# Performance work log

Measured on AMD Instinct MI355X. Metric: run time of the kernel, lower is better.

The kernel has to match this reference:

```python
import jax, jax.numpy as jnp
from jax import lax

D_MODEL = 1024
BATCH = 2
SEQ = 16384
DEPTH = 1
DEC_BATCH = 32
DEC_SEQ = 16
PAST_LEN = 2048

CHUNK = 64
Q_BLOCK = 128
EPS = 1e-6
ROPE_BASE = 10000.0
MLA_HEADS = 8
MLA_NOPE = 64
MLA_ROPE = 32
MLA_QK = MLA_NOPE + MLA_ROPE
MLA_V = 64
MLA_Q_RANK = 256
MLA_KV_RANK = 128
MLA_OUT = MLA_HEADS * MLA_V
RET_HEADS = 4
RET_DK = 128
RET_DV = 128
RET_OUT = RET_HEADS * RET_DV
D_MIX = MLA_OUT + RET_OUT
O_KV = MLA_Q_RANK
O_KR = O_KV + MLA_KV_RANK
O_RQ = O_KR + MLA_ROPE
O_RK = O_RQ + RET_HEADS * RET_DK
O_RV = O_RK + RET_HEADS * RET_DK
O_RG = O_RV + RET_OUT
IN_COLS = O_RG + RET_OUT
MEM_TOKENS = 256
MEM_HEADS = 4
MEM_DH = D_MODEL // MEM_HEADS
D_FF = 2816
CONV_W = 3


def rmsnorm(x, g):
    xf = x.astype(jnp.float32)
    y = xf * lax.rsqrt(jnp.mean(xf * xf, axis=-1, keepdims=True) + EPS)
    return (y * g.astype(jnp.float32)).astype(x.dtype)


def rope(x, pos, inv_freq):
    ang = pos.astype(jnp.float32)[:, None] * inv_freq[None, :]
    cos = jnp.cos(ang)[None, :, None, :]
    sin = jnp.sin(ang)[None, :, None, :]
    x1, x2 = jnp.split(x.astype(jnp.float32), 2, axis=-1)
    return jnp.concatenate([x1 * cos - x2 * sin, x2 * cos + x1 * sin], -1).astype(x.dtype)


def mla_freqs():
    return 1.0 / (ROPE_BASE ** (jnp.arange(0, MLA_ROPE, 2, dtype=jnp.float32) / MLA_ROPE))


def ret_freqs():
    return 1.0 / (ROPE_BASE ** jnp.linspace(0.0, 1.0, RET_DK // 2, dtype=jnp.float32))


def retention_log_decay():
    return jnp.log(1.0 - 2.0 ** (-5.0 - jnp.arange(RET_HEADS, dtype=jnp.float32)))


def mla_attend(q, pos_q, k, v, pos_k):
    s = jnp.einsum('bqhd,bkhd->bhqk', q, k).astype(jnp.float32) * (MLA_QK ** -0.5)
    allowed = (pos_k[None, :] // CHUNK) <= (pos_q[:, None] // CHUNK)
    s = jnp.where(allowed[None, None], s, -1e30)
    p = jax.nn.softmax(s, axis=-1).astype(v.dtype)
    return jnp.einsum('bhqk,bkhd->bqhd', p, v)


def retention_chunk(s_prev, q, k, v, log_g):
    L = q.shape[1]
    qf, kf, vf = q.astype(jnp.float32), k.astype(jnp.float32), v.astype(jnp.float32)
    idx = jnp.arange(L, dtype=jnp.float32)
    diff = idx[:, None] - idx[None, :]
    dmask = jnp.where(diff >= 0, jnp.exp(log_g[:, None, None] * jnp.maximum(diff, 0.0)), 0.0)
    inner = jnp.einsum('blhd,bmhd->bhlm', qf, kf) * dmask[None]
    o = jnp.einsum('bhlm,bmhe->blhe', inner, vf)
    q_dec = jnp.exp(log_g[None, :] * (idx[:, None] + 1.0))
    o = o + jnp.einsum('blhd,bhde->blhe', qf * q_dec[None, :, :, None], s_prev)
    k_dec = jnp.exp(log_g[None, :] * (L - 1.0 - idx)[:, None])
    s_new = jnp.exp(log_g * L)[None, :, None, None] * s_prev + jnp.einsum('blhd,blhe->bhde', kf * k_dec[None, :, :, None], vf)
    return s_new, o


def head_layernorm(o, g):
    mu = jnp.mean(o, axis=-1, keepdims=True)
    var = jnp.mean(jnp.square(o - mu), axis=-1, keepdims=True)
    y = (o - mu) * lax.rsqrt(var + EPS)
    return y.reshape(o.shape[0], o.shape[1], -1) * g.astype(jnp.float32)


def mem_kv(mem, mem_norm_g, w_ck, w_cv):
    m = rmsnorm(mem, mem_norm_g)
    return jnp.einsum('bmd,dhe->bmhe', m, w_ck), jnp.einsum('bmd,dhe->bmhe', m, w_cv)


def mem_attend(h, mk, mv, w_cq, w_co):
    b, t, _ = h.shape
    q = jnp.einsum('btd,dhe->bthe', h, w_cq)
    s = jnp.einsum('bthe,bmhe->bhtm', q, mk).astype(jnp.float32) * (MEM_DH ** -0.5)
    p = jax.nn.softmax(s, axis=-1).astype(mv.dtype)
    o = jnp.einsum('bhtm,bmhe->bthe', p, mv).reshape(b, t, MEM_HEADS * MEM_DH)
    return jnp.einsum('btc,cd->btd', o, w_co)


def conv_ffn(h, buf, w_up, conv_w, conv_b, w_down):
    t = h.shape[1]
    u = jnp.einsum('btd,df->btf', h, w_up)
    ext = jnp.concatenate([buf.astype(u.dtype), u], axis=1)
    c = conv_b + conv_w[0] * ext[:, 0:t]
    for j in range(1, CONV_W):
        c = c + conv_w[j] * ext[:, j:j + t]
    a, g = jnp.split(c, 2, axis=-1)
    y = jnp.einsum('btf,fd->btd', jax.nn.silu(a) * g, w_down)
    return y, ext[:, -(CONV_W - 1):]


def trunk_layer(x, pos, past_ckv, past_kr, ret_s0, mk, mv, conv_buf, w, is_prompt):
    b, t, _ = x.shape
    dt = x.dtype
    h = rmsnorm(x, w['norm_mix_g'])
    z = jnp.einsum('btd,dc->btc', h, w['w_in'])
    mf = mla_freqs()
    cq = rmsnorm(z[..., :O_KV], w['q_norm_g'])
    q = jnp.einsum('btr,rhd->bthd', cq, w['w_uq'])
    q = jnp.concatenate([q[..., :MLA_NOPE], rope(q[..., MLA_NOPE:], pos, mf)], -1)
    ckv = rmsnorm(z[..., O_KV:O_KR], w['kv_norm_g'])
    kr = rope(z[..., O_KR:O_RQ][:, :, None, :], pos, mf)[:, :, 0, :]
    if past_ckv is None:
        ckv_all, kr_all, pos_k = ckv, kr, pos
    else:
        ckv_all = jnp.concatenate([past_ckv.astype(dt), ckv], axis=1)
        kr_all = jnp.concatenate([past_kr.astype(dt), kr], axis=1)
        pos_k = jnp.arange(ckv_all.shape[1], dtype=jnp.int32)
    k_nope = jnp.einsum('bnr,rhd->bnhd', ckv_all, w['w_uk'])
    k = jnp.concatenate([k_nope, jnp.broadcast_to(kr_all[:, :, None, :], k_nope.shape[:3] + (MLA_ROPE,))], -1)
    v = jnp.einsum('bnr,rhd->bnhd', ckv_all, w['w_uv'])
    if is_prompt:
        nb = t // Q_BLOCK
        qb = q.reshape(b, nb, Q_BLOCK, MLA_HEADS, MLA_QK).transpose(1, 0, 2, 3, 4)
        pb = pos.reshape(nb, Q_BLOCK)
        ob = lax.map(lambda a: mla_attend(a[0], a[1], k, v, pos_k), (qb, pb))
        o_mla = ob.transpose(1, 0, 2, 3, 4).reshape(b, t, MLA_OUT)
    else:
        o_mla = mla_attend(q, pos, k, v, pos_k).reshape(b, t, MLA_OUT)
    rf = ret_freqs()
    rq = rope(z[..., O_RQ:O_RK].reshape(b, t, RET_HEADS, RET_DK), pos, rf)
    rk = rope(z[..., O_RK:O_RV].reshape(b, t, RET_HEADS, RET_DK), pos, rf) * (RET_DK ** -0.5)
    rv = z[..., O_RV:O_RG].reshape(b, t, RET_HEADS, RET_DV)
    log_g = retention_log_decay()
    s0 = ret_s0.astype(jnp.float32)
    if is_prompt:
        nc = t // CHUNK
        to_chunks = lambda a: a.reshape(b, nc, CHUNK, a.shape[2], a.shape[3]).transpose(1, 0, 2, 3, 4)
        s_fin, oc = lax.scan(lambda s, xs: retention_chunk(s, xs[0], xs[1], xs[2], log_g), s0,
                             (to_chunks(rq), to_chunks(rk), to_chunks(rv)))
        o_ret = oc.transpose(1, 0, 2, 3, 4).reshape(b, t, RET_HEADS, RET_DV)
    else:
        s_fin, o_ret = retention_chunk(s0, rq, rk, rv, log_g)
    o_ret = head_layernorm(o_ret, w['ret_gn_g']) * jax.nn.silu(z[..., O_RG:].astype(jnp.float32))
    mixed = jnp.concatenate([o_mla, o_ret.astype(dt)], axis=-1)
    x = x + jnp.einsum('btc,cd->btd', mixed, w['w_o'])
    x = x + mem_attend(rmsnorm(x, w['norm_mem_g']), mk, mv, w['w_cq'], w['w_co'])
    y, new_buf = conv_ffn(rmsnorm(x, w['norm_ffn_g']), conv_buf, w['w_up'], w['conv_w'], w['conv_b'], w['w_down'])
    x = x + y
    return x, ckv, kr, s_fin.astype(dt), new_buf


def setup_inputs(seed: int = 0) -> dict:
    key = jax.random.key(seed)
    ks = jax.random.split(key, 40)
    ctr = iter(range(40))
    f32 = jnp.float32
    L = DEPTH

    def nrm(shape, scale):
        return jax.random.normal(ks[next(ctr)], shape, f32) * scale

    def gain(shape):
        return 1.0 + nrm(shape, 0.02)

    return {
        'x_prompt': nrm((BATCH, SEQ, D_MODEL), 1.0),
        'x_sample': nrm((DEC_BATCH, DEC_SEQ, D_MODEL), 1.0),
        'cache_mla_ckv': nrm((L, DEC_BATCH, PAST_LEN, MLA_KV_RANK), 1.0),
        'cache_mla_krope': nrm((L, DEC_BATCH, PAST_LEN, MLA_ROPE), 1.0),
        'state_ret': nrm((L, DEC_BATCH, RET_HEADS, RET_DK, RET_DV), 0.3),
        'state_ffn_conv': nrm((L, DEC_BATCH, CONV_W - 1, 2 * D_FF), 1.0),
        'cache_mem_k': nrm((L, DEC_BATCH, MEM_TOKENS, MEM_HEADS, MEM_DH), 1.0),
        'cache_mem_v': nrm((L, DEC_BATCH, MEM_TOKENS, MEM_HEADS, MEM_DH), 1.0),
        'mem_prompt': nrm((BATCH, MEM_TOKENS, D_MODEL), 1.0),
        'norm_mix_g': gain((L, D_MODEL)),
        'w_in': nrm((L, D_MODEL, IN_COLS), D_MODEL ** -0.5),
        'q_norm_g': gain((L, MLA_Q_RANK)),
        'kv_norm_g': gain((L, MLA_KV_RANK)),
        'w_uq': nrm((L, MLA_Q_RANK, MLA_HEADS, MLA_QK), MLA_Q_RANK ** -0.5),
        'w_uk': nrm((L, MLA_KV_RANK, MLA_HEADS, MLA_NOPE), MLA_KV_RANK ** -0.5),
        'w_uv': nrm((L, MLA_KV_RANK, MLA_HEADS, MLA_V), MLA_KV_RANK ** -0.5),
        'ret_gn_g': gain((L, RET_OUT)),
        'w_o': nrm((L, D_MIX, D_MODEL), D_MIX ** -0.5),
        'norm_mem_g': gain((L, D_MODEL)),
        'mem_norm_g': gain((L, D_MODEL)),
        'w_cq': nrm((L, D_MODEL, MEM_HEADS, MEM_DH), D_MODEL ** -0.5),
        'w_ck': nrm((L, D_MODEL, MEM_HEADS, MEM_DH), D_MODEL ** -0.5),
        'w_cv': nrm((L, D_MODEL, MEM_HEADS, MEM_DH), D_MODEL ** -0.5),
        'w_co': nrm((L, MEM_HEADS * MEM_DH, D_MODEL), (MEM_HEADS * MEM_DH) ** -0.5),
        'norm_ffn_g': gain((L, D_MODEL)),
        'w_up': nrm((L, D_MODEL, 2 * D_FF), D_MODEL ** -0.5),
        'conv_w': nrm((L, CONV_W, 2 * D_FF), CONV_W ** -0.5),
        'conv_b': nrm((L, 2 * D_FF), 0.02),
        'w_down': nrm((L, D_FF, D_MODEL), D_FF ** -0.5),
        'final_norm_g': gain((D_MODEL,)),
    }


def reference(x_prompt, x_sample, cache_mla_ckv, cache_mla_krope, state_ret, state_ffn_conv,
              cache_mem_k, cache_mem_v, mem_prompt, norm_mix_g, w_in, q_norm_g, kv_norm_g,
              w_uq, w_uk, w_uv, ret_gn_g, w_o, norm_mem_g, mem_norm_g, w_cq, w_ck, w_cv, w_co,
              norm_ffn_g, w_up, conv_w, conv_b, w_down, final_norm_g):
    bp, tp, _ = x_prompt.shape
    ts = x_sample.shape[1]
    past = cache_mla_ckv.shape[2]
    pos_p = jnp.arange(tp, dtype=jnp.int32)
    pos_s = past + jnp.arange(ts, dtype=jnp.int32)
    hp, hs = x_prompt, x_sample
    p_ckv, p_kr, p_ret, p_conv, p_mk, p_mv = [], [], [], [], [], []
    s_ckv, s_kr, s_ret, s_conv = [], [], [], []
    for l in range(DEPTH):
        w = {'norm_mix_g': norm_mix_g[l], 'w_in': w_in[l], 'q_norm_g': q_norm_g[l],
             'kv_norm_g': kv_norm_g[l], 'w_uq': w_uq[l], 'w_uk': w_uk[l], 'w_uv': w_uv[l],
             'ret_gn_g': ret_gn_g[l], 'w_o': w_o[l], 'norm_mem_g': norm_mem_g[l],
             'w_cq': w_cq[l], 'w_co': w_co[l], 'norm_ffn_g': norm_ffn_g[l], 'w_up': w_up[l],
             'conv_w': conv_w[l], 'conv_b': conv_b[l], 'w_down': w_down[l]}
# ... rest of the reference not shown
```

## Files before the change

### kernel.hip

```cpp
#include <hip/hip_runtime.h>
#include <hip/hip_cooperative_groups.h>
#include <cstdio>
#include <cstdint>
namespace cg = cooperative_groups;

#define LAS __attribute__((address_space(3)))
typedef unsigned short bf16;
typedef short bf16x8 __attribute__((ext_vector_type(8)));
typedef float f32x2 __attribute__((ext_vector_type(2)));
typedef float f32x4 __attribute__((ext_vector_type(4)));
typedef float f32x16 __attribute__((ext_vector_type(16)));
typedef unsigned u32x2 __attribute__((ext_vector_type(2)));
typedef unsigned u32x4 __attribute__((ext_vector_type(4)));

constexpr int MP = 32768, MS = 512, MT = MP + MS, DM = 1024, SEQ = 16384, PAST = 2048;
constexpr int NZ = 2560;
constexpr int ZC_CKV = 256, ZC_KR = 384, ZC_RQ = 416, ZC_RK = 928, ZC_RV = 1440, ZC_RG = 1952, ZC_END = 2464;
constexpr int NFF = 2816, NUP = 5632;
constexpr float EPS = 1e-6f;
constexpr float LG2_10000 = 13.287712379549449f;
constexpr float LOG2E = 1.4426950408889634f;
constexpr size_t O_Y = 0;
constexpr size_t O_PCKV = (size_t)MT * DM;
constexpr size_t O_PKR = O_PCKV + (size_t)MP * 128;
// ... 455 lines not shown
#define FL_Y(tj) do { \
        const LAS unsigned char* vb = lds + 2 * KB + ((tj) & 1) * VB + (r32 * VP + 4 * hi) * 2; \
        constexpr int VPRE = NDB <= 4 ? NDB : 1;     \
        u32x2 vl[VPRE * 4], vh[VPRE * 4]; \
        _Pragma("unroll") for (int db = 0; db < VPRE; ++db) _Pragma("unroll") for (int ks = 0; ks < 4; ++ks) { const LAS unsigned char* vp = vb + (db * 32 * VP + 16 * ks) * 2; vl[db * 4 + ks] = *(const LAS u32x2*)vp; vh[db * 4 + ks] = *(const LAS u32x2*)(vp + 16); } \
        __builtin_amdgcn_sched_barrier(0); \
        float mxa = fmaxf(fmaxf(s0[0], s0[1]), s0[2]), mxb = fmaxf(fmaxf(s1[0], s1[1]), s1[2]); \
        _Pragma("unroll") for (int r = 3; r < 15; r += 2) { mxa = fmaxf(fmaxf(mxa, s0[r]), s0[r + 1]); mxb = fmaxf(fmaxf(mxb, s1[r]), s1[r + 1]); } \
        float mx = fmaxf(fmaxf(mxa, s0[15]), fmaxf(mxb, s1[15])); \
        mx = half_max(mx); \
        if ((tj) == 0 || __any(mx > 8.0f)) { \
            const float dl = ((tj) == 0 || mx > 8.0f) ? mx : 0.f; mref += dl; \
            const float al = __builtin_amdgcn_exp2f(-dl); lrun *= al; \
            if constexpr (MODE == 0) { const float nm_ = -mref; _Pragma("unroll") for (int r = 0; r < 16; ++r) negt[r] = nm_; } \
            _Pragma("unroll") for (int r = 0; r < 16; ++r) { s0[r] -= dl; s1[r] -= dl; } \
            _Pragma("unroll") for (int i = 0; i < NDB; ++i) _Pragma("unroll") for (int r = 0; r < 16; ++r) o[i][r] *= al; \
        } \
        float ls = 0.f; \
        _Pragma("unroll") for (int r = 0; r < 16; ++r) { s0[r] = __builtin_amdgcn_exp2f(s0[r]); s1[r] = __builtin_amdgcn_exp2f(s1[r]); ls += s0[r] + s1[r]; } \
        lrun += ls; \
        bf16x8 pf[4]; pf[0] = pack8(s0, 0); pf[1] = pack8(s0, 8); pf[2] = pack8(s1, 0); pf[3] = pack8(s1, 8); \
        __builtin_amdgcn_sched_barrier(0); \
        _Pragma("unroll") for (int db = 0; db < VPRE; ++db) _Pragma("unroll") for (int ks = 0; ks < 4; ++ks) { \
            const u32x4 v4 = (u32x4){vl[db * 4 + ks].x, vl[db * 4 + ks].y, vh[db * 4 + ks].x, vh[db * 4 + ks].y}; \
            o[db] = MFMA32(__builtin_bit_cast(bf16x8, v4), pf[ks], o[db]); } \
        _Pragma("unroll") for (int d2 = VPRE; d2 < NDB; ++d2) { u32x2 wl[4], wh[4]; \
            _Pragma("unroll") for (int q = 0; q < 4; ++q) { const LAS unsigned char* vp = vb + (d2 * 32 * VP + 16 * q) * 2; wl[q] = *(const LAS u32x2*)vp; wh[q] = *(const LAS u32x2*)(vp + 16); } \
            __builtin_amdgcn_sched_barrier(0); \
            _Pragma("unroll") for (int q = 0; q < 4; ++q) { const u32x4 v4 = (u32x4){wl[q].x, wl[q].y, wh[q].x, wh[q].y}; o[d2] = MFMA32(__builtin_bit_cast(bf16x8, v4), pf[q], o[d2]); } \
            __builtin_amdgcn_sched_barrier(0); } } while (0)
    for (int j = 0; j < NT; ++j) {
        const int buf = j & 1;
        if (j + 1 < NT) { if constexpr (MODE == 1) { FL_GLOADK(j + 1); FL_LSTOREK(buf ^ 1); FL_GLOADV(j + 1); FL_LSTOREV(buf ^ 1); } else { FL_GLOAD(j + 1); } }
        if (MODE == 1 || j <= jmax) { FL_X(j); FL_Y(j); }
        if constexpr (MODE == 0) { if (j + 1 < NT) { FL_LSTORE(buf ^ 1); } }
        __syncthreads();
    }
#undef FL_X
#undef FL_Y
    { const float lt = half_sum(lrun), inv = 1.f / lt;
      bf16* orow = Op + (size_t)(wid * 32 + r32) * opitch + 4 * hi;
#pragma unroll
      for (int db = 0; db < NDB; ++db)
#pragma unroll
          for (int rg = 0; rg < 4; ++rg) { u32x2 w; w.x = pk2(o[db][4 * rg] * inv, o[db][4 * rg + 1] * inv); w.y = pk2(o[db][4 * rg + 2] * inv, o[db][4 * rg + 3] * inv);
              *(u32x2*)(orow + 32 * db + 8 * rg) = w; } }
#undef FL_GLOAD
#undef FL_LSTORE
#undef FL_GLOADK
#undef FL_LSTOREK
#undef FL_GLOADV
#undef FL_LSTOREV
}

__device__ __forceinline__ void ret_kv_item(LAS unsigned char* lds, const bf16* Z, bf16* AT, int b, int c, int hh, float lg) {
    LAS bf16* KT = (LAS bf16*)lds; LAS bf16* VTt = KT + 128 * 72;
    const int tid_ = my_tid(lds); const int tid = tid_, lane = tid & 63, r32 = lane & 31, hi = lane >> 5; const int wid = __builtin_amdgcn_readfirstlane(tid >> 6);
    const int rowbase = b * SEQ + 64 * c;
#pragma unroll
    for (int i = 0; i < 2; ++i) { const int ci = tid + 512 * i, l = ci & 63, dc = ci >> 6; const bf16* zr = Z + (size_t)(rowbase + l) * NZ + hh * 128 + dc * 8;
        const u32x4 kr = *(const u32x4*)(zr + ZC_RK), vr = *(const u32x4*)(zr + ZC_RV); const float dec = ex2f((float)(63 - l) * lg);
#pragma unroll
        for (int e = 0; e < 4; ++e) { const unsigned kw = kr[e], vw = vr[e]; const int d = 8 * dc + 2 * e;
            KT[d * 72 + l] = f2bf(bflo(kw) * dec); KT[(d + 1) * 72 + l] = f2bf(bfhi(kw) * dec);
            VTt[d * 72 + l] = (bf16)(vw & 0xffffu); VTt[(d + 1) * 72 + l] = (bf16)(vw >> 16); } }
    __syncthreads();
    const int eb = wid >> 1, db0 = 2 * (wid & 1);
    f32x16 a0, a1;
#pragma unroll
    for (int r = 0; r < 16; ++r) { a0[r] = 0.f; a1[r] = 0.f; }
#pragma unroll
    for (int ks = 0; ks < 4; ++ks) {
        const bf16x8 af = *(const LAS bf16x8*)(VTt + (32 * eb + r32) * 72 + 16 * ks + 8 * hi);
        const bf16x8 b0 = *(const LAS bf16x8*)(KT + (32 * db0 + r32) * 72 + 16 * ks + 8 * hi), b1 = *(const LAS bf16x8*)(KT + (32 * db0 + 32 + r32) * 72 + 16 * ks + 8 * hi);
        a0 = MFMA32(af, b0, a0); a1 = MFMA32(af, b1, a1);
    }
    bf16* o = AT + (size_t)((b * 256 + c) * 4 + hh) * 16384;
#pragma unroll
    for (int r = 0; r < 16; ++r) { const int e = 32 * eb + crow(r, hi); o[e * 128 + 32 * db0 + r32] = f2bf(a0[r]); o[e * 128 + 32 * db0 + 32 + r32] = f2bf(a1[r]); }
    __syncthreads();
}
__device__ __forceinline__ void ret_scan(LAS unsigned char* lds, bf16* AT, float* out, int G, const float* lgs) {
    const int t_ = my_tid(lds);
    for (int idx = blockIdx.x * 512 + t_; idx < 2 * 4 * 128 * 128; idx += G * 512) {
        const int d = idx & 127, e = (idx >> 7) & 127, hh = (idx >> 14) & 3, b = idx >> 16;
        const float g64 = ex2f(64.f * lgs[hh]);
        bf16* p = AT + (size_t)(b * 256 * 4 + hh) * 16384 + e * 128 + d; float S = 0.f;
        for (int c = 0; c < 256; c += 8) { float a[8];
#pragma unroll
            for (int i = 0; i < 8; ++i) a[i] = bf2f(p[(size_t)(c + i) * 65536]);
#pragma unroll
            for (int i = 0; i < 8; ++i) { p[(size_t)(c + i) * 65536] = f2bf(S); S = g64 * S + a[i]; } }
        out[O_PRET + (size_t)((b * 4 + hh) * 128 + d) * 128 + e] = S;
    }
}
__device__ __forceinline__ void ret_out_item(LAS unsigned char* lds, const bf16* Z, const bf16* AT, const float* gn, bf16* MIXED, int b, int c, const float* lgs) {
    LAS bf16* VT4 = (LAS bf16*)lds;
    const int tid_ = my_tid(lds); const int tid = tid_, lane = tid & 63, r32 = lane & 31, hi = lane >> 5; const int wid = __builtin_amdgcn_readfirstlane(tid >> 6);
    const int rowbase = b * SEQ + 64 * c;
#pragma unroll
    for (int i = 0; i < 8; ++i) { const int ci = tid + 512 * i, l = ci & 63, ec = ci >> 6; const u32x4 vr = *(const u32x4*)(Z + (size_t)(rowbase + l) * NZ + ZC_RV + ec * 8);
#pragma unroll
        for (int e = 0; e < 4; ++e) { const unsigned vw = vr[e]; VT4[(8 * ec + 2 * e) * 72 + l] = (bf16)(vw & 0xffffu); VT4[(8 * ec + 2 * e + 1) * 72 + l] = (bf16)(vw >> 16); } }
    __syncthreads();
    const int hh = wid >> 1, lb = wid & 1, l = 32 * lb + r32, row = rowbase + l; const float lg = lgs[hh];
    bf16x8 qf[8];
#pragma unroll
    for (int ds = 0; ds < 8; ++ds) qf[ds] = *(const bf16x8*)(Z + (size_t)row * NZ + ZC_RQ + hh * 128 + 16 * ds + 8 * hi);
    f32x16 acc[4];
#pragma unroll
    for (int i = 0; i < 4; ++i)
#pragma unroll
        for (int r = 0; r < 16; ++r) acc[i][r] = 0.f;
    const bf16* Sp = AT + (size_t)((b * 256 + c) * 4 + hh) * 16384;
#pragma unroll
    for (int eb = 0; eb < 4; ++eb)
#pragma unroll
        for (int ds = 0; ds < 8; ++ds) { const bf16x8 w = *(const bf16x8*)(Sp + (32 * eb + r32) * 128 + 16 * ds + 8 * hi);
            acc[eb] = MFMA32(w, qf[ds], acc[eb]); if (ds == 3 || ds == 7) __builtin_amdgcn_sched_barrier(0); }
    { const float qd = ex2f((float)(l + 1) * lg);
#pragma unroll
      for (int i = 0; i < 4; ++i)
#pragma unroll
          for (int r = 0; r < 16; ++r) acc[i][r] *= qd; }
#pragma unroll
    for (int mb = 0; mb < 2; ++mb) {
        if (mb <= lb) {
            f32x16 st;
#pragma unroll
            for (int r = 0; r < 16; ++r) st[r] = 0.f;
#pragma unroll
            for (int ds = 0; ds < 8; ++ds) { const bf16x8 kf = *(const bf16x8*)(Z + (size_t)(rowbase + 32 * mb + r32) * NZ + ZC_RK + hh * 128 + 16 * ds + 8 * hi); st = MFMA32(kf, qf[ds], st); }
#pragma unroll
            for (int r = 0; r < 16; ++r) { const int m = 32 * mb + crow(r, hi), diff = l - m; st[r] = diff >= 0 ? st[r] * ex2f((float)diff * lg) : 0.f; }
            const bf16x8 pf0 = pack8(st, 0), pf1 = pack8(st, 8);
#pragma unroll
            for (int eb = 0; eb < 4; ++eb)
#pragma unroll
                for (int kk = 0; kk < 2; ++kk) { const LAS bf16* vp = VT4 + (hh * 128 + 32 * eb + r32) * 72 + 16 * (2 * mb + kk) + 4 * hi;
                    const u32x2 lo = *(const LAS u32x2*)vp, h2 = *(const LAS u32x2*)(vp + 8); const u32x4 v4 = (u32x4){lo.x, lo.y, h2.x, h2.y};
                    acc[eb] = MFMA32(__builtin_bit_cast(bf16x8, v4), kk ? pf1 : pf0, acc[eb]); }
        }
    }
    float s = 0.f;
#pragma unroll
    for (int i = 0; i < 4; ++i)
#pragma unroll
        for (int r = 0; r < 16; ++r) s += acc[i][r];
    s = half_sum(s); const float mean = s * (1.f / 128.f); float v = 0.f;
#pragma unroll
    for (int i = 0; i < 4; ++i)
#pragma unroll
        for (int r = 0; r < 16; ++r) { const float dd = acc[i][r] - mean; v += dd * dd; }
    v = half_sum(v); const float rstd = rsqrtf(v * (1.f / 128.f) + EPS);
#pragma unroll
    for (int eb = 0; eb < 4; ++eb)
#pragma unroll
        for (int rg = 0; rg < 4; ++rg) { const int e0 = 32 * eb + 8 * rg + 4 * hi;
            const u32x2 gt = *(const u32x2*)(Z + (size_t)row * NZ + ZC_RG + hh * 128 + e0); const f32x4 gg = *(const f32x4*)(gn + hh * 128 + e0);
            const float y0 = (acc[eb][4 * rg] - mean) * rstd * gg.x * silu(bflo(gt.x)), y1 = (acc[eb][4 * rg + 1] - mean) * rstd * gg.y * silu(bfhi(gt.x));
            const float y2 = (acc[eb][4 * rg + 2] - mean) * rstd * gg.z * silu(bflo(gt.y)), y3 = (acc[eb][4 * rg + 3] - mean) * rstd * gg.w * silu(bfhi(gt.y));
            u32x2 w; w.x = pk2(y0, y1); w.y = pk2(y2, y3); *(u32x2*)(MIXED + (size_t)row * 1024 + 512 + hh * 128 + e0) = w; }
    __syncthreads();
}
__device__ __forceinline__ void ret_sample_item(LAS unsigned char* lds, const bf16* Z, const float* S0, const float* gn, float* out, bf16* MIXED, int b, int hh, float lg) {
    LAS float* qT = (LAS float*)lds;
    LAS float* kT = qT + 2048;
    LAS float* vS = kT + 2048;
    LAS float* inn = vS + 2048;
    LAS float* QSp = inn + 256;
    LAS float* oS = QSp + 8192;
    const int tid_ = my_tid(lds); const int tid = tid_, lane = tid & 63; const int wid = __builtin_amdgcn_readfirstlane(tid >> 6);
    const int rowbase = MP + b * 16;
#pragma unroll
    for (int i = 0; i < 4; ++i) { const int idx = tid + 512 * i, l = idx >> 7, d = idx & 127; const bf16* zr = Z + (size_t)(rowbase + l) * NZ + hh * 128 + d;
        qT[d * 16 + l] = bf2f(zr[ZC_RQ]); kT[d * 16 + l] = bf2f(zr[ZC_RK]); vS[l * 128 + d] = bf2f(zr[ZC_RV]); }
// ... 295 lines not shown
#define XB_SPIN_CAP (1u << 22)
__device__ __forceinline__ unsigned xb_ld(unsigned* p)              { return __hip_atomic_load(p, __ATOMIC_RELAXED, __HIP_MEMORY_SCOPE_AGENT); }
__device__ __forceinline__ unsigned xb_add(unsigned* p, unsigned v) { return __hip_atomic_fetch_add(p, v, __ATOMIC_RELAXED, __HIP_MEMORY_SCOPE_AGENT); }
__device__ __forceinline__ unsigned xb_xcc_id() { return (unsigned)__builtin_amdgcn_s_getreg((3 << 11) | 20) & 0xFu; }
#define XB_SPIN(cond, bar) do { unsigned _sp = 0; while (cond) { __builtin_amdgcn_s_sleep(1); \
    if ((++_sp & 255u) == 0u) { if (xb_ld(&(bar)[XB_TMO])) break; if (_sp > XB_SPIN_CAP) { atomicAdd(&(bar)[XB_TMO], 1u); break; } } } } while (0)
struct XcdBarrier { unsigned* bar; unsigned x; volatile LAS unsigned* st; };
__device__ __forceinline__ XcdBarrier xcd_barrier_post(unsigned* bar, volatile LAS unsigned* st) {
    XcdBarrier b; b.bar = bar; b.x = xb_xcc_id(); b.st = st;
    if (threadIdx.x == 0) (void)xb_add(&bar[XB_XCNT(b.x)], 1u);
    return b;
}
__device__ __forceinline__ void xcd_barrier_complete(unsigned* bar, unsigned x, unsigned& nloc, unsigned& nx) {
    const unsigned G = gridDim.x * gridDim.y * gridDim.z;
    unsigned sum, cnt, mine, sp = 0u;
    for (;;) {
        sum = 0u; cnt = 0u; mine = 0u;
#pragma unroll
        for (unsigned j = 0; j < 16; ++j) { const unsigned c = xb_ld(&bar[XB_XCNT(j)]); sum += c; cnt += (c > 0u) ? 1u : 0u; mine = (j == x) ? c : mine; }
        if (sum == G) break;
        __builtin_amdgcn_s_sleep(1);
        if ((++sp & 255u) == 0u) { if (xb_ld(&bar[XB_TMO])) break; if (sp > XB_SPIN_CAP) { atomicAdd(&bar[XB_TMO], 1u); break; } }
    }
    nloc = mine > 0u ? mine : 1u; nx = cnt > 0u ? cnt : 1u;
}
__device__ __forceinline__ void xcd_barrier(const XcdBarrier& b, bool leader) {
    asm volatile("s_waitcnt vmcnt(0)" ::: "memory");
    __syncthreads();
    if (leader) {
        unsigned* bar = b.bar;
        __builtin_amdgcn_s_waitcnt(0);
        unsigned nloc = b.st[0], nx = b.st[1];
        if (nloc == 0u) { xcd_barrier_complete(bar, b.x, nloc, nx); b.st[0] = nloc; b.st[1] = nx; }
        const unsigned old = xb_add(&bar[XB_XSUB(b.x)], 1u);
        const unsigned gen = old / nloc;
        if (old + 1u == (gen + 1u) * nloc) {
            __builtin_amdgcn_fence(__ATOMIC_RELEASE, "agent");
            asm volatile("s_waitcnt vmcnt(0)" ::: "memory");
            const unsigned og = xb_add(&bar[XB_TOP], 1u);
            const unsigned tg = og / nx;
            if (og + 1u == (tg + 1u) * nx) xb_add(&bar[XB_TOPGEN], 1u);
            else XB_SPIN(xb_ld(&bar[XB_TOPGEN]) == tg, bar);
            __builtin_amdgcn_fence(__ATOMIC_ACQUIRE, "agent");
            xb_add(&bar[XB_XGEN(b.x)], 1u);
            asm volatile("s_waitcnt vmcnt(0)" ::: "memory");
        } else {
            XB_SPIN(xb_ld(&bar[XB_XGEN(b.x)]) == gen, bar);
            __builtin_amdgcn_fence(__ATOMIC_ACQUIRE, "agent");
            asm volatile("s_waitcnt vmcnt(0)" ::: "memory");
        }
    }
    __syncthreads();
}
constexpr size_t CTL_ZERO_BYTES = 65536;

struct Params { const float* in[30]; float* out; unsigned char* ws; };

#define GSYNC() do { XcdBarrier xb_; xb_.bar = (unsigned*)tab_get(lds, 31) + 1024; xb_.x = xb_xcc_id(); xb_.st = (volatile LAS unsigned*)(lds + TAB_OFF + 256); xcd_barrier(xb_, my_tid(lds) == 0); } while (0)
#define fresh_lane() (my_tid(lds) & 63)
#define LGS(a) float a[4]; _Pragma("unroll") for (int i_ = 0; i_ < 4; ++i_) a[i_] = log2f(1.0f - exp2f(-5.0f - (float)i_))

__global__ void __launch_bounds__(512, 2) mega_fwd(Params p) {
    extern __shared__ __attribute__((aligned(16))) unsigned char lds_raw[];
    LAS unsigned char* lds = (LAS unsigned char*)lds_raw;
    cg::grid_group grid = cg::this_grid();
    const int tid = threadIdx.x; const int wave = __builtin_amdgcn_readfirstlane(tid >> 6);
    const int G = gridDim.x, bx = blockIdx.x; const int vcu = (G % 8 == 0) ? (bx % 8) * (G / 8) + bx / 8 : bx;
    const int gw = vcu * 8 + wave, NGW = G * 8;
    { const unsigned hw = (unsigned)__builtin_amdgcn_s_getreg((5 << 11) | 4) & 63u; *(volatile LAS int*)(lds + TAB_OFF + 512 + 4 * hw) = tid >> 6; }
    if (tid == 0) { LAS unsigned long long* tab = (LAS unsigned long long*)(lds + TAB_OFF);
#pragma unroll
        for (int i = 0; i < 30; ++i) tab[i] = (unsigned long long)p.in[i];
        tab[30] = (unsigned long long)p.out; tab[31] = (unsigned long long)p.ws;
        ((volatile LAS unsigned*)(lds + TAB_OFF + 256))[0] = 0u; ((volatile LAS unsigned*)(lds + TAB_OFF + 256))[1] = 0u; }
    __syncthreads();
    (void)xcd_barrier_post((unsigned*)p.ws + 1024, (volatile LAS unsigned*)(lds + TAB_OFF + 256));

#define QNEXT(ctrw, dst) do { __syncthreads(); if (my_tid(lds) == 0) *(volatile LAS int*)(lds + TAB_OFF + 264) = (int)atomicAdd((unsigned*)tab_get(lds, 31) + 8192 + 64 * (ctrw), 1u); \
        __syncthreads(); dst = __builtin_amdgcn_readfirstlane(*(volatile LAS int*)(lds + TAB_OFF + 264)); } while (0)
#define SROWS (size_t)MP
    {
        const int lane = fresh_lane(); LAS float* scr = (LAS float*)(lds + wave * 16384);
        constexpr int I_IN = 16 * 77, I_UQ = 4 * 24, I_UK = 2 * 16, I_UV = 2 * 16, I_SQ = 16 * 32, I_UP = 16 * 176, I_DN = 44 * 32;
        constexpr int NITEMS = I_IN + I_UQ + I_UK + I_UV + 2 * I_SQ;
        for (int it = gw; it < NITEMS; it += NGW) {
            int r = it;
            if (r < I_IN) { p0_transpose_item(INP(10), 1024, ZC_END, WSB(WS_WIN), 1.f, 0, scr, r, lane); continue; } r -= I_IN;
            if (r < I_UQ) { p0_transpose_item(INP(13), 256, 768, WSB(WS_WUQ), 0.10206207261596577f * LOG2E, 0, scr, r, lane); continue; } r -= I_UQ;
            if (r < I_UK) { p0_transpose_item(INP(14), 128, 512, WSB(WS_WUK), 1.f, 0, scr, r, lane); continue; } r -= I_UK;
            if (r < I_UV) { p0_transpose_item(INP(15), 128, 512, WSB(WS_WUV), 1.f, 0, scr, r, lane); continue; } r -= I_UV;
            if (r < I_SQ) { p0_transpose_item(INP(21), 1024, 1024, WSB(WS_WCKV), 1.f, 0, scr, r, lane); continue; } r -= I_SQ;
            p0_transpose_item(INP(22), 1024, 1024, WSB(WS_WCKV), 1.f, 1024, scr, r, lane);
        }
        { const int t_ = my_tid(lds); bf16* WIN = WSB(WS_WIN); for (int i = bx * 512 + t_; i < 96 * 128; i += G * 512) ((u32x4*)(WIN + (size_t)ZC_END * 1024))[i] = (u32x4){0u, 0u, 0u, 0u}; }
        { const float* x_p = INP(0); const float* x_s = INP(1); const float* g = INP(9); bf16* H = WSB(WS_H);
          for (int m = gw; m < MP; m += 2 * NGW) { const int m1 = m + NGW;
              if (m1 < MP) rms_row2_to_bf16(x_p + (size_t)m * DM, x_p + (size_t)m1 * DM, g, H + (size_t)m * DM, H + (size_t)m1 * DM, lane); else rms_row_to_bf16(x_p + (size_t)m * DM, g, H + (size_t)m * DM, lane); }
          for (int m = gw; m < MS; m += NGW) rms_row_to_bf16(x_s + (size_t)m * DM, g, H + (size_t)(MP + m) * DM, lane); }
        { const float* mem_p = INP(8); const float* g = INP(19); bf16* MN = WSB(WS_MN);
          for (int m = gw; m < 512; m += NGW) rms_row_to_bf16(mem_p + (size_t)m * DM, g, MN + (size_t)m * DM, lane); }
    }
    if (gridDim.y > 1u) grid.sync();
    GSYNC();
    { pg8::Gemm g{WSB(WS_H), WSB(WS_WIN), MP, NZ, 1024, 1024, 1024}; pg8::StaticOrder S; S.init(MP, NZ, G, bx); pg8::EpiStoreBf16 E{WSB(WS_Z), NZ}; pg8::gemm_phase(lds, g, S, E); }
    GSYNC();
    {
        { pg8::Gemm g{WSB(WS_H) + SROWS * DM, WSB(WS_WIN), MS, NZ, 1024, 1024, 1024}; pg8::StaticOrder S; S.init(MS, NZ, G, bx); pg8::EpiStoreBf16 E{WSB(WS_Z) + SROWS * NZ, NZ}; pg8::gemm_phase(lds, g, S, E); }
        { pg8::Gemm g{WSB(WS_MN), WSB(WS_WCKV), 512, 2048, 1024, 1024, 1024}; pg8::StaticOrder S; S.init(512, 2048, G, (bx + G - 20) % G); pg8::EpiMemKV E{OUTP(), WSB(WS_MK)}; pg8::gemm_phase(lds, g, S, E); }
        { pg8::Gemm g{WSB(WS_WCKV) + (size_t)1024 * 1024, WSB(WS_MN), 1024, 512, 1024, 1024, 1024}; pg8::StaticOrder S; S.init(1024, 512, G, (bx + G - 36) % G); pg8::EpiStoreBf16 E{WSB(WS_MVT), 512}; pg8::gemm_phase(lds, g, S, E); }
        { const int lane = fresh_lane(); bf16 *Z = WSB(WS_Z), *CQN = WSB(WS_CQN), *CKV = WSB(WS_CKV), *KR = WSB(WS_KR); float* out = OUTP(); const float *qg = INP(11), *kvg = INP(12);
          for (;;) { int it; QNEXT(0, it); if (it >= MP / 64) break;
#pragma unroll 1
              for (int k = 0; k < 8; ++k) row_post(Z, CQN, CKV, KR, out, qg, kvg, it * 64 + wave * 8 + k, lane); } }
    }
    GSYNC();
    {
        { const int lane = fresh_lane(); bf16 *Z = WSB(WS_Z), *CQN = WSB(WS_CQN), *CKV = WSB(WS_CKV), *KR = WSB(WS_KR); float* out = OUTP(); const float *qg = INP(11), *kvg = INP(12);
          for (int m = gw; m < MS; m += NGW) row_post(Z, CQN, CKV, KR, out, qg, kvg, MP + m, lane); }
        { pg8::Gemm g{WSB(WS_CQN), WSB(WS_WUQ), MP, 768, 256, 256, 256}; pg8::StaticOrder S; S.init(MP, 768, G, bx); pg8::EpiStoreBf16 E{WSB(WS_Q), 768}; pg8::gemm_phase(lds, g, S, E); }
        { pg8::Gemm g{WSB(WS_CKV), WSB(WS_WUK), MP, 512, 128, 128, 128}; pg8::StaticOrder S; S.init(MP, 512, G, (bx + 128) % G); pg8::EpiStoreBf16 E{WSB(WS_KN), 512}; pg8::gemm_phase(lds, g, S, E); }
        { pg8::Gemm g{WSB(WS_WUV), WSB(WS_CKV), 512, MP, 128, 128, 128}; pg8::StaticOrder S; S.init(512, MP, G, (bx + 128) % G); pg8::EpiStoreBf16 E{WSB(WS_VT), MP}; pg8::gemm_phase(lds, g, S, E); }
        { LGS(lgs); const bf16* Z = WSB(WS_Z); bf16* AT = WSB(WS_AT);
          for (int it = vcu; it < 2 * 256 * 4; it += G) { const int hh = it & 3, c = (it >> 2) & 255, b = it >> 10; ret_kv_item(lds, Z, AT, b, c, hh, lgs[hh]); } }
    }
    GSYNC();
    {
        { pg8::Gemm g{WSB(WS_CQN) + SROWS * 256, WSB(WS_WUQ), MS, 768, 256, 256, 256}; pg8::StaticOrder S; S.init(MS, 768, G, bx); pg8::EpiStoreBf16 E{WSB(WS_Q) + SROWS * 768, 768}; pg8::gemm_phase(lds, g, S, E); }
        { LGS(lgs); ret_scan(lds, WSB(WS_AT), OUTP(), G, lgs); }
        { const bf16 *Q = WSB(WS_Q), *KN = WSB(WS_KN), *KR = WSB(WS_KR), *VT = WSB(WS_VT); bf16* MIXED = WSB(WS_MIXED);
          for (int pr = vcu; pr < 512; pr += G) { const int bh = pr >> 5, pi = pr & 31, b = bh >> 3, h = bh & 7; const size_t rb = (size_t)b * SEQ;
#pragma unroll 1
            for (int k = 0; k < 2; ++k) { const int qb = k == 0 ? 63 - pi : pi;
                flash_unit<96, 64, 0>(lds, Q + (rb + 256 * qb) * 768 + h * 96, 768, KN + rb * 512 + h * 64, 512, KR + rb * 32, VT + (size_t)(h * 64) * MP + rb, MP,
                                      MIXED + (rb + 256 * qb) * 1024 + h * 64, 1024, 4 * qb + 4, 4 * qb, 256 * qb); } } }
    }
    GSYNC();
    {
        constexpr int J_SQ = 16 * 32, J_UP = 16 * 176, J_DN = 44 * 32, NWT = (3 * J_SQ + J_UP + J_DN) / 8;
        for (;;) { int it; QNEXT(5, it); if (it >= 32 + 512 + 128 + NWT) break;
            if (it < 32) mla_sample_unit(lds, WS_Q, WS_OLAT, WS_MIXED, it);
            else if (it < 32 + 512) { LGS(lgs); const int i2 = it - 32; ret_out_item(lds, WSB(WS_Z), WSB(WS_AT), INP(16), WSB(WS_MIXED), i2 >> 8, i2 & 255, lgs); }
            else if (it < 32 + 512 + 128) { LGS(lgs); const int i3 = it - 32 - 512, hh = i3 & 3; ret_sample_item(lds, WSB(WS_Z), INP(4), INP(16), OUTP(), WSB(WS_MIXED), i3 >> 2, hh, lgs[hh]); }
            else { const int lane = fresh_lane(); LAS float* scr = (LAS float*)(lds + wave * 16384); int r = (it - 32 - 512 - 128) * 8 + wave;
                if (r < J_SQ) p0_transpose_item(INP(17), 1024, 1024, WSB(WS_WO), 1.f, 0, scr, r, lane);
                else if ((r -= J_SQ) < J_SQ) p0_transpose_item(INP(20), 1024, 1024, WSB(WS_WCQ), 0.0625f * LOG2E, 0, scr, r, lane);
                else if ((r -= J_SQ) < J_SQ) p0_transpose_item(INP(23), 1024, 1024, WSB(WS_WCO), 1.f, 0, scr, r, lane);
                else if ((r -= J_SQ) < J_UP) p0_transpose_item(INP(25), 1024, NUP, WSB(WS_WUP), 1.f, 0, scr, r, lane, 1);
                else { r -= J_UP; p0_transpose_item(INP(28), NFF, 1024, WSB(WS_WDN), 1.f, 0, scr, r, lane); } } }
    }
    GSYNC();
    { pg8::Gemm g{WSB(WS_MIXED), WSB(WS_WO), MP, 1024, 1024, 1024, 1024}; pg8::StaticOrder S; S.init(MP, 1024, G, bx); pg8::EpiResid E{INP(0), OUTP()}; pg8::gemm_phase(lds, g, S, E); }
    GSYNC();
    {
        { pg8::Gemm g{WSB(WS_MIXED) + SROWS * DM, WSB(WS_WO), MS, 1024, 1024, 1024, 1024}; pg8::StaticOrder S; S.init(MS, 1024, G, bx); pg8::EpiResid E{INP(1), OUTP() + SROWS * DM}; pg8::gemm_phase(lds, g, S, E); }
        { const int lane = fresh_lane(); const float* X = OUTP(); const float* g = INP(18); bf16* H = WSB(WS_H);
          for (;;) { int it; QNEXT(1, it); if (it >= MP / 64) break;
#pragma unroll 1
              for (int k = 0; k < 8; k += 2) { const int m = it * 64 + wave * 8 + k; rms_row2_to_bf16(X + (size_t)m * DM, X + (size_t)(m + 1) * DM, g, H + (size_t)m * DM, H + (size_t)(m + 1) * DM, lane); } } }
    }
    GSYNC();
    {
        { pg8::Gemm g{WSB(WS_H), WSB(WS_WCQ), MP, 1024, 1024, 1024, 1024}; pg8::StaticOrder S; S.init(MP, 1024, G, bx); pg8::EpiStoreBf16 E{WSB(WS_QC), 1024}; pg8::gemm_phase(lds, g, S, E); }
        { const int lane = fresh_lane(); const float* X = OUTP(); const float* g = INP(18); bf16* H = WSB(WS_H);
          for (int m = MP + gw; m < MT; m += NGW) rms_row_to_bf16(X + (size_t)m * DM, g, H + (size_t)m * DM, lane); }
    }
    GSYNC();
    {
        { pg8::Gemm g{WSB(WS_H) + SROWS * DM, WSB(WS_WCQ), MS, 1024, 1024, 1024, 1024}; pg8::StaticOrder S; S.init(MS, 1024, G, bx); pg8::EpiStoreBf16 E{WSB(WS_QC) + SROWS * DM, 1024}; pg8::gemm_phase(lds, g, S, E); }
        { const bf16 *QC = WSB(WS_QC), *MK = WSB(WS_MK), *MVT = WSB(WS_MVT); bf16* OC = WSB(WS_OC);
          for (;;) { int it; QNEXT(2, it); if (it >= 512) break;
              const int bh = it >> 6, qb = it & 63, b = bh >> 2, hh = bh & 3; const size_t rb = (size_t)b * SEQ + 256 * qb;
              flash_unit<256, 256, 1>(lds, QC + rb * 1024 + hh * 256, 1024, MK + (size_t)(b * 256) * 1024 + hh * 256, 1024, nullptr, MVT + (size_t)(hh * 256) * 512 + b * 256, 512,
                                      OC + rb * 1024 + hh * 256, 1024, 4, 1000, 0); } }
    }
    GSYNC();
    { float* X = OUTP(); pg8::Gemm g{WSB(WS_OC), WSB(WS_WCO), MP, 1024, 1024, 1024, 1024}; pg8::StaticOrder S; S.init(MP, 1024, G, bx); pg8::EpiResid E{X, X}; pg8::gemm_phase(lds, g, S, E); }
    GSYNC();
    {
        const int lane = fresh_lane(); const bf16* QC = WSB(WS_QC); bf16* OC = WSB(WS_OCS) - SROWS * DM; const float *c_mk = INP(6), *c_mv = INP(7); const float* X = OUTP(); const float* g = INP(24); bf16* H = WSB(WS_H);
        for (;;) { int it; QNEXT(3, it); if (it >= 128 + MP / 64) break;
            if (it < 128) cross_sample_item(lds, QC, c_mk, c_mv, OC, it >> 2, it & 3);
            else {
#pragma unroll 1
                for (int k = 0; k < 8; k += 2) { const int m = (it - 128) * 64 + wave * 8 + k; rms_row2_to_bf16(X + (size_t)m * DM, X + (size_t)(m + 1) * DM, g, H + (size_t)m * DM, H + (size_t)(m + 1) * DM, lane); } } }
    }
    GSYNC();
    { pg8::Gemm g{WSB(WS_H), WSB(WS_WUP), MP, NUP, 1024, 1024, 1024}; pg8::StaticOrder S; S.init(MP, NUP, G, bx); pg8::EpiUpConv E{WSB(WS_ACT), WSB(WS_HB), OUTP(), INP(26), INP(27), lds}; pg8::gemm_phase(lds, g, S, E); }
    GSYNC();
    {
#pragma unroll 1
        for (int pc = 0; pc < 4; ++pc) { pg8::Gemm g{WSB(WS_OCS) + 256 * pc, WSB(WS_WCO) + 256 * pc, MS, 1024, 256, 1024, 1024}; pg8::StaticOrder S; S.init(MS, 1024, G, (bx + G - 8 * pc) % G); pg8::EpiAtomicAdd E{OUTP() + SROWS * DM}; pg8::gemm_phase(lds, g, S, E); }
        { const bf16* HB = WSB(WS_HB); bf16* ACT = WSB(WS_ACT); const float *cw = INP(26), *cb = INP(27);
          for (;;) { int it; QNEXT(6, it); if (it >= MP / 64 / 4) break;
#pragma unroll 1
              for (int k = 0; k < 4; ++k) conv_fix_item(lds, HB, it * 4 + k, cw, cb, ACT); } }
    }
    GSYNC();
    {
        { const int lane = fresh_lane(); const float* X = OUTP(); const float* g = INP(24); bf16* H = WSB(WS_H);
          for (int m = MP + gw; m < MT; m += NGW) rms_row_to_bf16(X + (size_t)m * DM, g, H + (size_t)m * DM, lane); }
        { float* X = OUTP(); pg8::Gemm g{WSB(WS_ACT), WSB(WS_WDN), MP, 1024, NFF, NFF, NFF}; pg8::StaticOrder S; S.init(MP, 1024, G, bx); pg8::EpiResid E{X, X}; pg8::gemm_phase(lds, g, S, E); }
    }
    GSYNC();
    {
        { pg8::Gemm g{WSB(WS_H) + SROWS * DM, WSB(WS_WUP), MS, NUP, 1024, 1024, 1024}; pg8::StaticOrder S; S.init(MS, NUP, G, bx); pg8::EpiUpConvS E{WSB(WS_ACT) + SROWS * NFF, OUTP(), INP(26), INP(27), INP(5), lds}; pg8::gemm_phase(lds, g, S, E); }
        { const int lane = fresh_lane(); float* X = OUTP(); const float* g = INP(29);
          for (;;) { int it; QNEXT(4, it); if (it >= MP / 64) break;
#pragma unroll 1
              for (int k = 0; k < 8; ++k) rms_row_f32_inplace(X + (size_t)(it * 64 + wave * 8 + k) * DM, g, lane); } }
    }
    GSYNC();
    {
#pragma unroll 1
        for (int pc = 0; pc < 4; ++pc) { const int k0 = pc < 2 ? 768 * pc : 1536 + 640 * (pc - 2), kl = pc < 2 ? 768 : 640;
            pg8::Gemm g{WSB(WS_ACT) + SROWS * NFF + k0, WSB(WS_WDN) + k0, MS, 1024, kl, NFF, NFF}; pg8::StaticOrder S; S.init(MS, 1024, G, (bx + G - 8 * pc) % G); pg8::EpiAtomicAdd E{OUTP() + SROWS * DM}; pg8::gemm_phase(lds, g, S, E); }
    }
    GSYNC();
    { const int lane = fresh_lane(); float* X = OUTP(); const float* g = INP(29); for (int m = MP + gw; m < MT; m += NGW) rms_row_f32_inplace(X + (size_t)m * DM, g, lane); }
}

extern "C" void kernel_launch(void* const* d_in, const int* in_sizes, int n_in, void* d_out, int out_size, void* d_ws, size_t ws_size, hipStream_t stream) {
    static int grid = 0;
    if (grid == 0) {
        if (n_in != 30 || (size_t)out_size != O_END || ws_size < WS_END) { fprintf(stderr, "kernel_launch: unexpected problem (n_in %d, out %d, ws %zu)\n", n_in, out_size, ws_size); grid = -1; return; }
        int dev = 0, cus = 0, per_cu = 0;
        (void)hipGetDevice(&dev); (void)hipDeviceGetAttribute(&cus, hipDeviceAttributeMultiprocessorCount, dev);
        if (hipFuncSetAttribute((const void*)mega_fwd, hipFuncAttributeMaxDynamicSharedMemorySize, LDS_BYTES) != hipSuccess) { fprintf(stderr, "kernel_launch: hipFuncSetAttribute failed\n"); grid = -1; return; }
        if (hipOccupancyMaxActiveBlocksPerMultiprocessor(&per_cu, (const void*)mega_fwd, 512, LDS_BYTES) != hipSuccess || per_cu < 1) { fprintf(stderr, "kernel_launch: occupancy query says %d\n", per_cu); per_cu = 1; }
        (void)hipGetLastError();
        grid = cus;
    }
// ... 10 lines not shown
```

Before: 2.658 ms.

## Move weight transposes to prologue and pack retention scan to bf16 pairs

The transposes of W_o, cross-attention Q/O, FFN up and FFN down weights move out of the mid-kernel work queue and into the first prologue phase, alongside the other weight transposes. This shortens the later phase that runs MLA sample, retention output and retention sample work. Separately, the retention chunk-state scan now has each thread handle two adjacent columns with 32-bit packed loads and stores, and only half the threads of each block take part. The cost is a heavier prologue, since all transposes now sit in front of the first GEMM, and lower thread occupancy in the scan loop.

Result: no change. 2.635 ms (-0.9%).

```diff
diff --git a/kernel.hip b/kernel.hip
--- a/kernel.hip
+++ b/kernel.hip
@@ -561,16 +561,16 @@
 }
 __device__ __forceinline__ void ret_scan(LAS unsigned char* lds, bf16* AT, float* out, int G, const float* lgs) {
     const int t_ = my_tid(lds);
-    for (int idx = blockIdx.x * 512 + t_; idx < 2 * 4 * 128 * 128; idx += G * 512) {
-        const int d = idx & 127, e = (idx >> 7) & 127, hh = (idx >> 14) & 3, b = idx >> 16;
+    for (int idx = blockIdx.x * 256 + t_; t_ < 256 && idx < 2 * 4 * 128 * 64; idx += G * 256) {
+        const int d = (idx & 63) * 2, e = (idx >> 6) & 127, hh = (idx >> 13) & 3, b = idx >> 15;
         const float g64 = ex2f(64.f * lgs[hh]);
-        bf16* p = AT + (size_t)(b * 256 * 4 + hh) * 16384 + e * 128 + d; float S = 0.f;
-        for (int c = 0; c < 256; c += 8) { float a[8];
-#pragma unroll
-            for (int i = 0; i < 8; ++i) a[i] = bf2f(p[(size_t)(c + i) * 65536]);
-#pragma unroll
-            for (int i = 0; i < 8; ++i) { p[(size_t)(c + i) * 65536] = f2bf(S); S = g64 * S + a[i]; } }
-        out[O_PRET + (size_t)((b * 4 + hh) * 128 + d) * 128 + e] = S;
+        unsigned* p = (unsigned*)(AT + (size_t)(b * 256 * 4 + hh) * 16384 + e * 128 + d); float S0 = 0.f, S1 = 0.f;
+        for (int c = 0; c < 256; c += 8) { unsigned a[8];
+#pragma unroll
+            for (int i = 0; i < 8; ++i) a[i] = p[(size_t)(c + i) * 32768];
+#pragma unroll
+            for (int i = 0; i < 8; ++i) { p[(size_t)(c + i) * 32768] = pk2(S0, S1); S0 = g64 * S0 + bflo(a[i]); S1 = g64 * S1 + bfhi(a[i]); } }
+        float* o = out + O_PRET + (size_t)((b * 4 + hh) * 128 + d) * 128 + e; o[0] = S0; o[128] = S1;
     }
 }
 __device__ __forceinline__ void ret_out_item(LAS unsigned char* lds, const bf16* Z, const bf16* AT, const float* gn, bf16* MIXED, int b, int c, const float* lgs) {
@@ -1032,15 +1032,20 @@
     {
         const int lane = fresh_lane(); LAS float* scr = (LAS float*)(lds + wave * 16384);
         constexpr int I_IN = 16 * 77, I_UQ = 4 * 24, I_UK = 2 * 16, I_UV = 2 * 16, I_SQ = 16 * 32, I_UP = 16 * 176, I_DN = 44 * 32;
-        constexpr int NITEMS = I_IN + I_UQ + I_UK + I_UV + 2 * I_SQ;
+        constexpr int NITEMS = I_IN + I_UQ + I_UK + I_UV + 5 * I_SQ + I_UP + I_DN;
         for (int it = gw; it < NITEMS; it += NGW) {
             int r = it;
             if (r < I_IN) { p0_transpose_item(INP(10), 1024, ZC_END, WSB(WS_WIN), 1.f, 0, scr, r, lane); continue; } r -= I_IN;
             if (r < I_UQ) { p0_transpose_item(INP(13), 256, 768, WSB(WS_WUQ), 0.10206207261596577f * LOG2E, 0, scr, r, lane); continue; } r -= I_UQ;
             if (r < I_UK) { p0_transpose_item(INP(14), 128, 512, WSB(WS_WUK), 1.f, 0, scr, r, lane); continue; } r -= I_UK;
             if (r < I_UV) { p0_transpose_item(INP(15), 128, 512, WSB(WS_WUV), 1.f, 0, scr, r, lane); continue; } r -= I_UV;
+            if (r < I_SQ) { p0_transpose_item(INP(17), 1024, 1024, WSB(WS_WO), 1.f, 0, scr, r, lane); continue; } r -= I_SQ;
+            if (r < I_SQ) { p0_transpose_item(INP(20), 1024, 1024, WSB(WS_WCQ), 0.0625f * LOG2E, 0, scr, r, lane); continue; } r -= I_SQ;
             if (r < I_SQ) { p0_transpose_item(INP(21), 1024, 1024, WSB(WS_WCKV), 1.f, 0, scr, r, lane); continue; } r -= I_SQ;
-            p0_transpose_item(INP(22), 1024, 1024, WSB(WS_WCKV), 1.f, 1024, scr, r, lane);
+            if (r < I_SQ) { p0_transpose_item(INP(22), 1024, 1024, WSB(WS_WCKV), 1.f, 1024, scr, r, lane); continue; } r -= I_SQ;
+            if (r < I_SQ) { p0_transpose_item(INP(23), 1024, 1024, WSB(WS_WCO), 1.f, 0, scr, r, lane); continue; } r -= I_SQ;
+            if (r < I_UP) { p0_transpose_item(INP(25), 1024, NUP, WSB(WS_WUP), 1.f, 0, scr, r, lane, 1); continue; } r -= I_UP;
+            p0_transpose_item(INP(28), NFF, 1024, WSB(WS_WDN), 1.f, 0, scr, r, lane);
         }
         { const int t_ = my_tid(lds); bf16* WIN = WSB(WS_WIN); for (int i = bx * 512 + t_; i < 96 * 128; i += G * 512) ((u32x4*)(WIN + (size_t)ZC_END * 1024))[i] = (u32x4){0u, 0u, 0u, 0u}; }
         { const float* x_p = INP(0); const float* x_s = INP(1); const float* g = INP(9); bf16* H = WSB(WS_H);
@@ -1086,17 +1091,10 @@
     }
     GSYNC();
     {
-        constexpr int J_SQ = 16 * 32, J_UP = 16 * 176, J_DN = 44 * 32, NWT = (3 * J_SQ + J_UP + J_DN) / 8;
-        for (;;) { int it; QNEXT(5, it); if (it >= 32 + 512 + 128 + NWT) break;
+        for (;;) { int it; QNEXT(5, it); if (it >= 32 + 512 + 128) break;
             if (it < 32) mla_sample_unit(lds, WS_Q, WS_OLAT, WS_MIXED, it);
             else if (it < 32 + 512) { LGS(lgs); const int i2 = it - 32; ret_out_item(lds, WSB(WS_Z), WSB(WS_AT), INP(16), WSB(WS_MIXED), i2 >> 8, i2 & 255, lgs); }
-            else if (it < 32 + 512 + 128) { LGS(lgs); const int i3 = it - 32 - 512, hh = i3 & 3; ret_sample_item(lds, WSB(WS_Z), INP(4), INP(16), OUTP(), WSB(WS_MIXED), i3 >> 2, hh, lgs[hh]); }
-            else { const int lane = fresh_lane(); LAS float* scr = (LAS float*)(lds + wave * 16384); int r = (it - 32 - 512 - 128) * 8 + wave;
-                if (r < J_SQ) p0_transpose_item(INP(17), 1024, 1024, WSB(WS_WO), 1.f, 0, scr, r, lane);
-                else if ((r -= J_SQ) < J_SQ) p0_transpose_item(INP(20), 1024, 1024, WSB(WS_WCQ), 0.0625f * LOG2E, 0, scr, r, lane);
-                else if ((r -= J_SQ) < J_SQ) p0_transpose_item(INP(23), 1024, 1024, WSB(WS_WCO), 1.f, 0, scr, r, lane);
-                else if ((r -= J_SQ) < J_UP) p0_transpose_item(INP(25), 1024, NUP, WSB(WS_WUP), 1.f, 0, scr, r, lane, 1);
-                else { r -= J_UP; p0_transpose_item(INP(28), NFF, 1024, WSB(WS_WDN), 1.f, 0, scr, r, lane); } } }
+            else { LGS(lgs); const int i3 = it - 32 - 512, hh = i3 & 3; ret_sample_item(lds, WSB(WS_Z), INP(4), INP(16), OUTP(), WSB(WS_MIXED), i3 >> 2, hh, lgs[hh]); } }
     }
     GSYNC();
     { pg8::Gemm g{WSB(WS_MIXED), WSB(WS_WO), MP, 1024, 1024, 1024, 1024}; pg8::StaticOrder S; S.init(MP, 1024, G, bx); pg8::EpiResid E{INP(0), OUTP()}; pg8::gemm_phase(lds, g, S, E); }
```
